# Performance work log

Measured on AMD Instinct MI355X. Metric: run time of the kernel, lower is better.

## Reference

```python
import math
import jax
import jax.numpy as jnp
from jax import lax

D_MODEL = 1024
BATCH = 4
SEQ = 8192
DEPTH = 2

CTX_LEN = 256
GRID_W = 64
D_MIX = D_MODEL
D_FF = 4 * D_MODEL
N_MOD = 6
EPS = 1e-6

HY_WIDTH = D_MIX // 4
HY_ORDER = 2
HY_SHORT = 3
HY_EMB = 33
HY_BANDS = (HY_EMB - 1) // 2
HY_FFN = 64
HY_TARGET = 1e-2
HY_FAST_PCT = 0.3
HY_SLOW_PCT = 1.5
HY_COLS = (HY_ORDER + 1) * HY_WIDTH
HY_FILT_OUT = 2 * HY_ORDER * HY_WIDTH

RET_DK = 64
RET_DV = 64
RET_HEADS = (D_MIX // 4) // RET_DV
RET_CHUNK = 128
RET_COLS = RET_HEADS * (2 * RET_DK + 2 * RET_DV)

MLA_V = 64
MLA_HEADS = (D_MIX // 2) // MLA_V
MLA_NOPE = 64
MLA_ROPE = 32
MLA_QK = MLA_NOPE + MLA_ROPE
MLA_Q_LORA = D_MODEL // 4
MLA_KV_LORA = D_MODEL // 8
MLA_COLS = MLA_Q_LORA + MLA_KV_LORA + MLA_ROPE
ROPE_BASE = 10000.0
ATTN_BLOCK = 128

IN_COLS = HY_COLS + RET_COLS + MLA_COLS


def rms_norm(x, gain):
    xf = x.astype(jnp.float32)
    y = xf * lax.rsqrt(jnp.mean(xf * xf, axis=-1, keepdims=True) + EPS)
    return (y * gain.astype(jnp.float32)).astype(x.dtype)


def modulate(x, gain, shift, scale):
    return rms_norm(x, gain) * (1 + scale) + shift


def ada_terms(cond, w, b):
    m = jax.nn.silu(cond) @ w + b
    return jnp.split(m[..., None, :], N_MOD, axis=-1)


def squared_relu_mlp(h, w1, w2):
    return jnp.square(jax.nn.relu(h @ w1)) @ w2


def short_conv(u, w, b):
    L = u.shape[1]
    pad = HY_SHORT // 2
    up = jnp.pad(u, ((0, 0), (pad, pad), (0, 0)))
    out = b
    for j in range(HY_SHORT):
        out = out + up[:, j:j + L] * w[j]
    return out


def hyena_filter_spectrum(L, w1, b1, sin_freq, w2, b2, w3):
    f32 = jnp.float32
    t = jnp.linspace(0.0, 1.0, L, dtype=f32)[:, None]
    bands = jnp.linspace(1e-4, HY_BANDS - 1, HY_BANDS, dtype=f32)[None, :]
    ang = (2.0 * math.pi / L) * jnp.arange(L, dtype=f32)[:, None] * bands
    z = jnp.concatenate([t, jnp.cos(ang), -jnp.sin(ang)], axis=-1)
    h = jnp.sin(sin_freq[0] * (z @ w1 + b1))
    h = jnp.sin(sin_freq[1] * (h @ w2 + b2))
    h = (h @ w3).reshape(L, 2, HY_ORDER, HY_WIDTH)
    max_decay = math.log(HY_TARGET) / HY_FAST_PCT
    min_decay = math.log(HY_TARGET) / HY_SLOW_PCT
    deltas = jnp.abs(jnp.linspace(min_decay, max_decay, HY_WIDTH, dtype=f32))
    h = h * jnp.exp(-t[:, :, None, None] * deltas)
    fwd, bwd = h[:, 0], h[:, 1]
    kern = jnp.concatenate([(fwd[0] + bwd[0])[None], fwd[1:], jnp.zeros_like(fwd[:1]), bwd[1:][::-1]], axis=0)
    kern = kern / jnp.sum(jnp.abs(kern), axis=0, keepdims=True)
    return jnp.fft.rfft(kern, axis=0)


def long_conv(z, kf, bias):
    L = z.shape[1]
    zf = z.astype(jnp.float32)
    y = jnp.fft.irfft(jnp.fft.rfft(zf, n=2 * L, axis=1) * kf, n=2 * L, axis=1)[:, :L]
    return (y + zf * bias).astype(z.dtype)


def hyena_mixer(u, conv_w, conv_b, w1, b1, sin_freq, w2, b2, w3, bias):
    f32 = jnp.float32
    L = u.shape[1]
    u = short_conv(u, conv_w, conv_b)
    x1, x2, v = jnp.split(u, 3, axis=-1)
    kf = hyena_filter_spectrum(L, w1.astype(f32), b1.astype(f32), sin_freq.astype(f32),
                               w2.astype(f32), b2.astype(f32), w3.astype(f32))
    bias = bias.astype(f32)
    z = x1 * long_conv(v, kf[:, 0], bias[0])
    return x2 * long_conv(z, kf[:, 1], bias[1])


def retention_heads(cols):
    B, L, _ = cols.shape
    hk, hv = RET_HEADS * RET_DK, RET_HEADS * RET_DV
    q, k, v, g = jnp.split(cols, [hk, 2 * hk, 2 * hk + hv], axis=-1)
    to_heads = lambda a, d: a.reshape(B, L, RET_HEADS, d).transpose(0, 2, 1, 3)
    return to_heads(q, RET_DK), to_heads(k, RET_DK) * RET_DK ** -0.5, to_heads(v, RET_DV), g


def retention_final_state(k, v, log_gamma):
    L = k.shape[2]
    w = jnp.exp(log_gamma[:, None] * (L - 1 - jnp.arange(L, dtype=jnp.float32)))
    return jnp.einsum('bhld,bhle,hl->bhde', k.astype(jnp.float32), v.astype(jnp.float32), w)


def retention_chunkwise(q, k, v, log_gamma, s0):
    f32 = jnp.float32
    B, H, L, dk = q.shape
    dv = v.shape[-1]
    C = RET_CHUNK
    N = L // C
    qc = q.astype(f32).reshape(B, H, N, C, dk)
    kc = k.astype(f32).reshape(B, H, N, C, dk)
    vc = v.astype(f32).reshape(B, H, N, C, dv)
    pos = jnp.arange(C, dtype=f32)
    lg = log_gamma[:, None]
    diff = pos[:, None] - pos[None, :]
    decay = jnp.where(diff >= 0, jnp.exp(lg[:, :, None] * jnp.maximum(diff, 0.0)), 0.0)
    scores = jnp.einsum('bhncd,bhnmd->bhncm', qc, kc) * decay[:, None]
    inner = jnp.einsum('bhncm,bhnme->bhnce', scores, vc)
    zeta = jnp.exp(lg * (C - 1 - pos))
    xi = jnp.exp(lg * (pos + 1))
    chunk_kv = jnp.einsum('bhnmd,bhnme,hm->nbhde', kc, vc, zeta)
    g_chunk = jnp.exp(log_gamma * C)[:, None, None]

    def step(s, kv):
        return g_chunk * s + kv, s

    _, s_prev = lax.scan(step, s0.astype(f32), chunk_kv)
    cross = jnp.einsum('bhncd,nbhde,hc->bhnce', qc, s_prev, xi)
    return (inner + cross).reshape(B, H, L, dv)


def retention_bidir(q, k, v, lg_f, lg_b, s_f, s_b):
    flip = lambda a: jnp.flip(a, axis=2)
    out_f = retention_chunkwise(q, k, v, lg_f, s_f)
    out_b = flip(retention_chunkwise(flip(q), flip(k), flip(v), lg_b, s_b))
    return out_f + out_b


def retention_output(o, g):
    B, H, L, dv = o.shape
    o = o * lax.rsqrt(jnp.mean(o * o, axis=-1, keepdims=True) + EPS)
    o = o.transpose(0, 2, 1, 3).reshape(B, L, H * dv).astype(g.dtype)
    return jax.nn.silu(g) * o


def axial_rope_tables(L, dtype):
    f32 = jnp.float32
    rows = L // GRID_W
    row = jnp.repeat(jnp.arange(rows), GRID_W).astype(f32)
    col = jnp.tile(jnp.arange(GRID_W), rows).astype(f32)
    n_freq = MLA_ROPE // 4
    inv = ROPE_BASE ** (-jnp.arange(n_freq, dtype=f32) / n_freq)
    ang_r = row[:, None] * inv
    ang_c = col[:, None] * inv
    return tuple(a[:, None, :].astype(dtype) for a in
                 (jnp.cos(ang_r), jnp.sin(ang_r), jnp.cos(ang_c), jnp.sin(ang_c)))


def rotate(x, cos, sin):
    x1, x2 = jnp.split(x, 2, axis=-1)
    return jnp.concatenate([x1 * cos - x2 * sin, x1 * sin + x2 * cos], axis=-1)


def apply_axial_rope(x, cos_r, sin_r, cos_c, sin_c):
    xr, xc = jnp.split(x, 2, axis=-1)
    return jnp.concatenate([rotate(xr, cos_r, sin_r), rotate(xc, cos_c, sin_c)], axis=-1)


def mla_split(cols):
    return jnp.split(cols, [MLA_Q_LORA, MLA_Q_LORA + MLA_KV_LORA], axis=-1)


def mla_queries(c_q, q_norm_g, w_uq, rope):
    B, L, _ = c_q.shape
    q = (rms_norm(c_q, q_norm_g) @ w_uq).reshape(B, L, MLA_HEADS, MLA_QK)
    q_nope, q_rope = q[..., :MLA_NOPE], q[..., MLA_NOPE:]
    if rope is not None:
        q_rope = apply_axial_rope(q_rope, *rope)
    return jnp.concatenate([q_nope, q_rope], axis=-1) * MLA_QK ** -0.5


def mla_keys_values(c_kv, k_rope, kv_norm_g, w_ukv, rope):
    B, L, _ = c_kv.shape
    kv = (rms_norm(c_kv, kv_norm_g) @ w_ukv).reshape(B, L, MLA_HEADS, MLA_NOPE + MLA_V)
    k_nope, v = kv[..., :MLA_NOPE], kv[..., MLA_NOPE:]
    k_rope = k_rope[:, :, None, :]
    if rope is not None:
        k_rope = apply_axial_rope(k_rope, *rope)
    k = jnp.concatenate([k_nope, jnp.broadcast_to(k_rope, (B, L, MLA_HEADS, MLA_ROPE))], axis=-1)
    return k, v


def block_softmax_attention(q, k, v):
    B, Lq, H, dq = q.shape
    nb = Lq // ATTN_BLOCK
    qb = jnp.moveaxis(q.reshape(B, nb, ATTN_BLOCK, H, dq), 1, 0)

    def one_block(qi):
        s = jnp.einsum('bqhd,bkhd->bhqk', qi, k, preferred_element_type=jnp.float32)
        p = jax.nn.softmax(s, axis=-1).astype(v.dtype)
        return jnp.einsum('bhqk,bkhd->bqhd', p, v)

    o = lax.map(one_block, qb)
    return jnp.moveaxis(o, 0, 1).reshape(B, Lq, H * v.shape[-1])


def trunk_layer(x, xc, c, c_ctx, rope, p, last):
    f32 = jnp.float32
    sh1, sc1, ga1, sh2, sc2, ga2 = ada_terms(c, p['w_ada'], p['b_ada'])
    csh1, csc1, cga1, csh2, csc2, cga2 = ada_terms(c_ctx, p['w_ada'], p['b_ada'])

    u = modulate(x, p['norm1_g'], sh1, sc1) @ p['w_in']
    uc = modulate(xc, p['norm1_g'], csh1, csc1) @ p['w_in']
    u_hy, u_ret, u_mla = jnp.split(u, [HY_COLS, HY_COLS + RET_COLS], axis=-1)
    uc_hy, uc_ret, uc_mla = jnp.split(uc, [HY_COLS, HY_COLS + RET_COLS], axis=-1)
    hy_params = (p['hy_conv_w'], p['hy_conv_b'], p['hy_ffn_w1'], p['hy_ffn_b1'], p['hy_sin_freq'],
                 p['hy_ffn_w2'], p['hy_ffn_b2'], p['hy_ffn_w3'], p['hy_bias'])

    hy = hyena_mixer(u_hy, *hy_params)

    lg = jnp.log1p(-jnp.exp(p['ret_log_decay'].astype(f32)))
    q, k, v, g = retention_heads(u_ret)
    cq, ck, cv, cg = retention_heads(uc_ret)
    s_f = retention_final_state(ck, cv, lg[0])
    s_b = retention_final_state(jnp.flip(ck, axis=2), jnp.flip(cv, axis=2), lg[1])
    ret = retention_output(retention_bidir(q, k, v, lg[0], lg[1], s_f, s_b), g)

    lcq, lckv, lkr = mla_split(u_mla)
    ccq, cckv, ckr = mla_split(uc_mla)
    k_ctx, v_ctx = mla_keys_values(cckv, ckr, p['mla_kv_norm_g'], p['mla_w_ukv'], None)
    k_lat, v_lat = mla_keys_values(lckv, lkr, p['mla_kv_norm_g'], p['mla_w_ukv'], rope)
    q_lat = mla_queries(lcq, p['mla_q_norm_g'], p['mla_w_uq'], rope)
    att = block_softmax_attention(q_lat, jnp.concatenate([k_lat, k_ctx], axis=1),
                                  jnp.concatenate([v_lat, v_ctx], axis=1))

    x = x + ga1 * (jnp.concatenate([hy, ret, att], axis=-1) @ p['w_out'])
    x = x + ga2 * squared_relu_mlp(modulate(x, p['norm2_g'], sh2, sc2), p['mlp_w1'], p['mlp_w2'])

    if not last:
        hy_c = hyena_mixer(uc_hy, *hy_params)
        zero = jnp.zeros_like(s_f)
# ... rest of the reference not shown
```

## Files before the change

kernel.hip:

```cpp
#include <hip/hip_runtime.h>
#include <hip/hip_cooperative_groups.h>
namespace cg = cooperative_groups;

#ifndef MULTI_LAUNCH
#define MULTI_LAUNCH 0
#endif

#define DI __device__ __forceinline__
#define NI __device__ __noinline__
typedef unsigned short u16;
typedef short bf16x8 __attribute__((ext_vector_type(8)));
typedef float f32x16 __attribute__((ext_vector_type(16)));
typedef __bf16 bf2_t __attribute__((ext_vector_type(2)));
typedef unsigned u32x4 __attribute__((ext_vector_type(4)));
#define MFMA32(a, b, c) __builtin_amdgcn_mfma_f32_32x32x16_bf16((a), (b), (c), 0, 0, 0)

constexpr int NB = 4, SEQ = 8192, LCTX = 256, DM = 1024, DFF = 4096;
constexpr int TLAT = NB * SEQ;
constexpr int TALL = TLAT + NB * LCTX;
constexpr int NIN = 2208, NINP = 2304;
constexpr int LKEY = SEQ + LCTX;
constexpr int NCH = 66;
constexpr int SMEM_BYTES = 73728;
#ifndef SUBSEL
// ... 17 lines not shown
constexpr size_t OFF_H2F = OFF_H + (size_t)TALL * 1024 * 2;
constexpr size_t OFF_H2C = OFF_H2F + (size_t)8192 * 64 * 4;
constexpr size_t OFF_KC = OFF_H2C + (size_t)256 * 64 * 4;
constexpr size_t OFF_BIG = OFF_KC + (size_t)2 * 256 * 512 * 4;
constexpr size_t OFF_UT = OFF_BIG;
constexpr size_t OFF_UTC = OFF_UT + (size_t)NB * 768 * SEQ * 2;
constexpr size_t OFF_RET = OFF_UTC + (size_t)NB * 768 * LCTX * 2;
constexpr size_t OFF_CQ = OFF_RET + (size_t)TALL * 1024 * 2;
constexpr size_t OFF_CKV = OFF_CQ + (size_t)TALL * 256 * 2;
constexpr size_t OFF_Q = OFF_CKV + (size_t)TALL * 128 * 2;
constexpr size_t OFF_KF = OFF_Q + (size_t)TALL * 768 * 2;
constexpr size_t OFF_VT = OFF_KF + (size_t)NB * 8 * LKEY * 96 * 2;
constexpr size_t OFF_ST = OFF_VT + (size_t)NB * 8 * 64 * LKEY * 2;
constexpr size_t OFF_KSPEC = OFF_ST + (size_t)2 * 16 * NCH * 4096 * 4;
constexpr size_t OFF_END = OFF_KSPEC + (size_t)2 * 256 * 2 * 8192 * 8;
constexpr size_t OFF_BAR = OFF_END;
constexpr size_t OFF_ACT = OFF_BIG;
static_assert(OFF_ACT + (size_t)TALL * 4096 * 2 <= OFF_END, "act fits");
static_assert(OFF_END + 16384 <= (size_t)536870912, "workspace");

struct Params {
  const float* in[27];
  float* out;
  char* ws;
};
enum { I_X = 0, I_C, I_CTX, I_CCTX, I_WADA, I_BADA, I_N1G, I_N2G, I_WIN, I_WOUT, I_HCW, I_HCB, I_HW1, I_HB1, I_HSF, I_HW2,
       I_HB2, I_HW3, I_HBIAS, I_RLD, I_QNG, I_WUQ, I_KVNG, I_WUKV, I_W1, I_W2, I_FNG };

DI int tidx() { int t = __builtin_amdgcn_workitem_id_x(); asm volatile("" : "+v"(t)); return t; }
DI u16 f2bf(float x) { return __builtin_bit_cast(u16, (__bf16)x); }
DI float bf2f(u16 v) { return __uint_as_float(((unsigned)v) << 16); }
DI unsigned pack2(float a, float b) { bf2_t v; v[0] = (__bf16)a; v[1] = (__bf16)b; return __builtin_bit_cast(unsigned, v); }
DI float wave_sum(float v) {
#pragma unroll
  for (int o = 32; o > 0; o >>= 1) v += __shfl_xor(v, o);
  return v;
}
DI int crow(int reg, int h) { return (reg & 3) + 8 * (reg >> 2) + 4 * h; }
DI float bfe(u32x4 v, int j) {
  unsigned w = v[j >> 1];
  return __uint_as_float((j & 1) ? (w & 0xffff0000u) : (w << 16));
}
DI u16 bfu(u32x4 v, int j) {
  unsigned w = v[j >> 1];
  return (u16)((j & 1) ? (w >> 16) : (w & 0xffffu));
}
DI float silu_f(float x) { return x / (1.f + __expf(-x)); }
DI void row_info(int row, int& b, int& t, int& key, int& cond) {
  if (row < TLAT) { b = row >> 13; t = row & 8191; key = t; cond = b; }
  else { int rc = row - TLAT; b = rc >> 8; t = rc & 255; key = SEQ + t; cond = 4; }
}
DI int chunk_row0(int b, int ci) { return ci < 2 ? TLAT + b * LCTX + ci * 128 : b * SEQ + (ci - 2) * 128; }
DI float rope_apply(const float2* __restrict__ tab, float val, int jj, int t) {
  float partner = __shfl_xor(val, 8);
  int pos = (jj & 16) ? 128 + (t & 63) : (t >> 6);
  float2 cs = tab[pos * 8 + (jj & 7)];
  return (jj & 8) ? (val * cs.x + partner * cs.y) : (val * cs.x - partner * cs.y);
}

DI void convT_item(const float* __restrict__ src, u16* __restrict__ dst, int K, int N, int Npad, const float* __restrict__ gain,
                   int item, float* tile, bool perm = false) {
  int ntn = Npad >> 6;
  int kt = item / ntn, nt = item - kt * ntn;
  int k0 = kt * 64, n0 = nt * 64;
  int c = tidx() & 63, q = tidx() >> 6;
#pragma unroll 4
  for (int i = 0; i < 16; i++) {
    int kk = i * 4 + q, n = n0 + c;
    float v = 0.f;
    if (n < N) { int sn = perm ? ((n & 511) >> 6) * 128 + (n >> 9) * 64 + (n & 63) : n; v = src[(size_t)(k0 + kk) * N + sn]; if (gain) v *= gain[k0 + kk]; }
    tile[kk * 65 + c] = v;
  }
  __syncthreads();
#pragma unroll 4
  for (int i = 0; i < 16; i++) {
    int nn = i * 4 + q;
    dst[(size_t)(n0 + nn) * K + k0 + c] = f2bf(tile[c * 65 + nn]);
  }
  __syncthreads();
}

DI void phase_s0(const Params& p, char* smem) {
  const int per_layer = 576 + 256 + 1024 + 1024 + 48 + 32;
  const int n_conv = 2 * per_layer, n_mod = 2 * 96, n_tw = 32 + 6;
  const int total = n_conv + n_mod + n_tw;
  for (int it = blockIdx.x; it < total; it += gridDim.x) {
    if (it < n_conv) {
      int l = it / per_layer, r = it - l * per_layer;
      char* wl = p.ws + OFF_W + (size_t)l * WL_SIZE;
      float* tile = (float*)smem;
      if (r < 576) convT_item(p.in[I_WIN] + (size_t)l * 1024 * NIN, (u16*)(wl + WL_WIN), 1024, NIN, NINP, nullptr, r, tile);
      else if ((r -= 576) < 256) convT_item(p.in[I_WOUT] + (size_t)l * 1024 * 1024, (u16*)(wl + WL_WOUT), 1024, 1024, 1024, nullptr, r, tile);
      else if ((r -= 256) < 1024) convT_item(p.in[I_W1] + (size_t)l * 1024 * 4096, (u16*)(wl + WL_W1), 1024, 4096, 4096, nullptr, r, tile);
      else if ((r -= 1024) < 1024) convT_item(p.in[I_W2] + (size_t)l * 4096 * 1024, (u16*)(wl + WL_W2), 4096, 1024, 1024, nullptr, r, tile);
      else if ((r -= 1024) < 48) convT_item(p.in[I_WUQ] + (size_t)l * 256 * 768, (u16*)(wl + WL_WUQ), 256, 768, 768, p.in[I_QNG] + l * 256, r, tile);
      else { r -= 48; convT_item(p.in[I_WUKV] + (size_t)l * 128 * 1024, (u16*)(wl + WL_WUKV), 128, 1024, 1024, p.in[I_KVNG] + l * 128, r, tile, true); }
    } else if (it < n_conv + n_mod) {
      int r = it - n_conv;
      int l = r / 96, n0 = (r - l * 96) * 64;
      float* sc = (float*)smem;
      float* red = sc + 5120;
      for (int i = tidx(); i < 5120; i += 256) {
        int rr = i >> 10, k = i & 1023;
        float cv = rr < 4 ? p.in[I_C][rr * 1024 + k] : p.in[I_CCTX][k];
        sc[i] = cv / (1.f + expf(-cv));
      }
      __syncthreads();
      int nn = tidx() & 63, kq = tidx() >> 6;
      float a0 = 0, a1 = 0, a2 = 0, a3 = 0, a4 = 0;
      const float* w = p.in[I_WADA] + ((size_t)l * 1024 + kq * 256) * 6144 + n0 + nn;
#pragma unroll 8
      for (int k = 0; k < 256; k++) {
        float wv = w[(size_t)k * 6144];
        int kk = kq * 256 + k;
        a0 += sc[kk] * wv; a1 += sc[1024 + kk] * wv; a2 += sc[2048 + kk] * wv; a3 += sc[3072 + kk] * wv; a4 += sc[4096 + kk] * wv;
      }
      red[(kq * 5 + 0) * 64 + nn] = a0; red[(kq * 5 + 1) * 64 + nn] = a1; red[(kq * 5 + 2) * 64 + nn] = a2;
      red[(kq * 5 + 3) * 64 + nn] = a3; red[(kq * 5 + 4) * 64 + nn] = a4;
      __syncthreads();
      if (tidx() < 64) {
        float* mod = (float*)(p.ws + OFF_MOD);
        float bb = p.in[I_BADA][l * 6144 + n0 + nn];
        for (int rr = 0; rr < 5; rr++) {
          float s = red[(0 * 5 + rr) * 64 + nn] + red[(1 * 5 + rr) * 64 + nn] + red[(2 * 5 + rr) * 64 + nn] + red[(3 * 5 + rr) * 64 + nn];
          mod[(size_t)(l * 5 + rr) * 6144 + n0 + nn] = s + bb;
        }
      }
      __syncthreads();
    } else {
      int q = it - n_conv - n_mod;
      if (q < 32) {
        int n = q * 256 + tidx();
        float sn, cs;
        sincospif((float)n / 8192.f, &sn, &cs);
        ((float2*)(p.ws + OFF_TW))[n] = make_float2(cs, -sn);
      } else {
        int e = (q - 32) * 256 + tidx();
        int pos = e >> 3, f = e & 7;
        float pv = pos < 128 ? (float)pos : (float)(pos - 128);
        float inv = powf(10000.f, -(float)f / 8.f);
        float sn, cs;
        sincosf(pv * inv, &sn, &cs);
        ((float2*)(p.ws + OFF_ROPE))[e] = make_float2(cs, sn);
      }
    }
  }
}

DI void filt_a_item(const Params& p, int l, int Lf, float* h2out, int pos) {
  int lane = tidx() & 63;
  float tpos = (float)pos / (float)(Lf - 1);
  float zval = 0.f;
  if (lane == 0) zval = tpos;
  else if (lane < 33) {
    int jj = (lane - 1) & 15;
    float band = 1e-4f + (float)jj * ((15.f - 1e-4f) / 15.f);
    float ang = ((float)(6.283185307179586 / (double)Lf)) * (float)pos * band;
    zval = lane < 17 ? cosf(ang) : -sinf(ang);
  }
  const float* w1 = p.in[I_HW1] + l * 33 * 64;
  const float* w2 = p.in[I_HW2] + l * 64 * 64;
  float acc = p.in[I_HB1][l * 64 + lane];
  for (int i = 0; i < 33; i++) acc += __shfl(zval, i) * w1[i * 64 + lane];
  float h1 = sinf(p.in[I_HSF][l * 128 + lane] * acc);
  float acc2 = p.in[I_HB2][l * 64 + lane];
  for (int i = 0; i < 64; i++) acc2 += __shfl(h1, i) * w2[i * 64 + lane];
  h2out[(size_t)pos * 64 + lane] = sinf(p.in[I_HSF][l * 128 + 64 + lane] * acc2);
}

DI void phase_norm(const Params& p, int l, int which, int nrows, bool with_filter) {
  const int lane = tidx() & 63, wid = tidx() >> 6;
  const bool first = (l == 0 && which == 1);
  const int n_norm = nrows >> 3;
  const int n_fa = with_filter ? (8192 / 4 + (l == 0 ? 256 / 4 : 0)) : 0;
  const float* gsrc = p.in[which == 1 ? I_N1G : I_N2G] + l * 1024;
  u16* H = (u16*)(p.ws + OFF_H);
  for (int it = blockIdx.x; it < n_norm + n_fa; it += gridDim.x) {
    if (it < n_norm) {
      int row = it * 8 + wid * 2;
      const float* src;
      int cond;
      if (row < TLAT) { src = (first ? p.in[I_X] : p.out) + (size_t)row * 1024; cond = row >> 13; }
      else { src = (first ? p.in[I_CTX] : (const float*)(p.ws + OFF_XC)) + (size_t)(row - TLAT) * 1024; cond = 4; }
      const float* m = (const float*)(p.ws + OFF_MOD) + (size_t)(l * 5 + cond) * 6144 + (which == 1 ? 0 : 3072);
      float4 v[8];
      float ssq0 = 0.f, ssq1 = 0.f;
#pragma unroll
      for (int i = 0; i < 4; i++) {
        v[i] = *(const float4*)(src + i * 256 + lane * 4);
        v[4 + i] = *(const float4*)(src + 1024 + i * 256 + lane * 4);
      }
#pragma unroll
      for (int i = 0; i < 4; i++) {
        ssq0 += v[i].x * v[i].x + v[i].y * v[i].y + v[i].z * v[i].z + v[i].w * v[i].w;
        ssq1 += v[4 + i].x * v[4 + i].x + v[4 + i].y * v[4 + i].y + v[4 + i].z * v[4 + i].z + v[4 + i].w * v[4 + i].w;
      }
      ssq0 = wave_sum(ssq0); ssq1 = wave_sum(ssq1);
      float rstd0 = rsqrtf(ssq0 * (1.f / 1024.f) + 1e-6f), rstd1 = rsqrtf(ssq1 * (1.f / 1024.f) + 1e-6f);
#pragma unroll
      for (int i = 0; i < 4; i++) {
        int col = i * 256 + lane * 4;
        float4 g = *(const float4*)(gsrc + col), sh = *(const float4*)(m + col), sc = *(const float4*)(m + 1024 + col);
        float gx = g.x * (1.f + sc.x), gy = g.y * (1.f + sc.y), gz = g.z * (1.f + sc.z), gw = g.w * (1.f + sc.w);
        *(uint2*)(H + (size_t)row * 1024 + col) = make_uint2(pack2(v[i].x * rstd0 * gx + sh.x, v[i].y * rstd0 * gy + sh.y),
                                                             pack2(v[i].z * rstd0 * gz + sh.z, v[i].w * rstd0 * gw + sh.w));
        *(uint2*)(H + (size_t)(row + 1) * 1024 + col) = make_uint2(pack2(v[4 + i].x * rstd1 * gx + sh.x, v[4 + i].y * rstd1 * gy + sh.y),
                                                                   pack2(v[4 + i].z * rstd1 * gz + sh.z, v[4 + i].w * rstd1 * gw + sh.w));
      }
    } else {
      int q = it - n_norm;
      if (q < 2048) filt_a_item(p, l, 8192, (float*)(p.ws + OFF_H2F), q * 4 + wid);
// ... 447 lines not shown
            float v = acc[reg] * rs[row - mt * 256];
            if (j >= 64) {
              int b, t, key, cond;
              row_info(row, b, t, key, cond);
              float vr = rope_apply((const float2*)(p.ws + OFF_ROPE), v, r, t);
              if (row < TLAT) v = vr;
            }
            Q[(size_t)row * 768 + col] = f2bf(v * qscale);
          }
        });
    } else if ((q -= n_uq) < n_ukv) {
      int mt = q >> 3, nt = q & 7;
      if (nt < 4) {
        if (SUB_ON(1)) gemm_tile<true, false, false>((const u16*)(p.ws + OFF_CKV), 128, (const u16*)(wl + WL_WUKV), 128, 128, mt * 256, nt * 128, nullptr, 0, smem,
          [&](int bm, int bn, const f32x16& acc, const float* rs) __attribute__((always_inline)) {
        const int lz_ = tidx() & 63, r = lz_ & 31, h = lz_ >> 5;
            int hd = bn >> 6, j = (bn & 63) + r;
#pragma unroll
            for (int reg = 0; reg < 16; reg++) {
              int row = bm + crow(reg, h), b, t, key, cond;
              row_info(row, b, t, key, cond);
              KF[((size_t)(b * 8 + hd) * LKEY + key) * 96 + j] = f2bf(acc[reg] * rs[row - mt * 256]);
            }
          });
      } else {
        if (SUB_ON(1)) gemm_tile<true, true, true>((const u16*)(p.ws + OFF_CKV), 128, (const u16*)(wl + WL_WUKV), 128, 128, mt * 256, nt * 128, nullptr, 0, smem,
          [&](int bm, int bn, const f32x16& acc, const float* rs) __attribute__((always_inline)) {
        const int lz_ = tidx() & 63, r = lz_ & 31, h = lz_ >> 5;
            int row = bm + r, b, t, key, cond;
            row_info(row, b, t, key, cond);
            float rr = rs[row - mt * 256];
            int hd = (bn - 512) >> 6, e0 = (bn - 512) & 63;
            u16* dstp = VT + ((size_t)(b * 8 + hd) * 64 + e0) * LKEY + key;
#pragma unroll
            for (int reg = 0; reg < 16; reg++) dstp[(size_t)crow(reg, h) * LKEY] = f2bf(acc[reg] * rr);
          });
      }
    } else if ((q -= n_ukv) < n_r1) {
      int bh = q / NCH, ci = q - bh * NCH;
      if (SUB_ON(2)) ret_kv_item(p, l, bh >> 2, bh & 3, ci, smem);
    } else if ((q -= n_r1) < n_ff) {
      if (SUB_ON(3)) filt_fft_item(p, l, q >> 8, q & 255, smem);
    } else {
      q -= n_ff;
      if (SUB_ON(4)) filt_ctx_item(p, l, q >> 8, q & 255, smem);
    }
  }
}

DI void phase_scan(const Params& p, int l) {
  float* ST = (float*)(p.ws + OFF_ST);
  for (int idx = blockIdx.x * 256 + tidx(); idx < 2 * 16 * 4096; idx += gridDim.x * 256) {
    int dir = idx >> 16, bh = (idx >> 12) & 15, el = idx & 4095, hh = bh & 3;
    float* base = ST + (size_t)((dir * 16 + bh) * NCH) * 4096 + el;
    float lg = log1pf(-expf(p.in[I_RLD][l * 8 + dir * 4 + hh]));
    float gC = expf(lg * 128.f);
    float s = 0.f;
    if (dir == 0) {
      for (int ci = 0; ci < NCH; ci++) { float tmp = base[(size_t)ci * 4096]; base[(size_t)ci * 4096] = s; s = gC * s + tmp; }
    } else {
      for (int ci = 1; ci >= 0; ci--) { float tmp = base[(size_t)ci * 4096]; base[(size_t)ci * 4096] = s; s = gC * s + tmp; }
      for (int ci = NCH - 1; ci >= 2; ci--) { float tmp = base[(size_t)ci * 4096]; base[(size_t)ci * 4096] = s; s = gC * s + tmp; }
    }
  }
}

DI void attn_item(const Params& p, int b, int hh, int qrow0, int key0, int nkeys, char* smem) {
  u16* Ks = (u16*)smem;
  u16* Vs = Ks + 64 * 104;
  const u16* Q = (const u16*)(p.ws + OFF_Q);
  const u16* KF = (const u16*)(p.ws + OFF_KF);
  const u16* VT = (const u16*)(p.ws + OFF_VT);
  u16* MIX = (u16*)(p.ws + OFF_H);
  int tid_o = tidx();
  asm volatile("" : "+v"(tid_o));
  const int tid = tid_o, lane = tid & 63, wid = tid >> 6, r = lane & 31, h = lane >> 5;
  const int qrow = qrow0 + wid * 32 + r;
  bf16x8 qf[6];
#pragma unroll
  for (int ks = 0; ks < 6; ks++) qf[ks] = *(const bf16x8*)(Q + (size_t)qrow * 768 + hh * 96 + ks * 16 + h * 8);
  f32x16 o0, o1;
#pragma unroll
  for (int e = 0; e < 16; e++) { o0[e] = 0.f; o1[e] = 0.f; }
  float m = -1e30f, lsum = 0.f;
  const u32x4* kbase = (const u32x4*)(KF + ((size_t)(b * 8 + hh) * LKEY + key0) * 96);
  const u16* vbase = VT + (size_t)(b * 8 + hh) * 64 * LKEY + key0;
  u32x4 rk[3], rv[2];
  const int nt = nkeys >> 6;
#define ATT_GLOAD(T)                                                                                                        \
  {                                                                                                                         \
    const int t_ = (T);                                                                                                     \
    _Pragma("unroll") for (int i = 0; i < 3; i++) rk[i] = kbase[(size_t)t_ * 768 + tid + 256 * i];                          \
    _Pragma("unroll") for (int i = 0; i < 2; i++) { int id = tid + 256 * i; rv[i] = *(const u32x4*)(vbase + (size_t)(id >> 3) * LKEY + t_ * 64 + (id & 7) * 8); } \
  }
  ATT_GLOAD(0)
  for (int t = 0; t < nt; t++) {
    __syncthreads();
#pragma unroll
    for (int i = 0; i < 3; i++) { int id = tid + 256 * i; int kr = id / 12, c = id - kr * 12; *(u32x4*)(Ks + kr * 104 + c * 8) = rk[i]; }
#pragma unroll
    for (int i = 0; i < 2; i++) { int id = tid + 256 * i; *(u32x4*)(Vs + (id >> 3) * 72 + (id & 7) * 8) = rv[i]; }
    __syncthreads();
    if (t + 1 < nt) ATT_GLOAD(t + 1)
    f32x16 s0, s1;
#pragma unroll
    for (int e = 0; e < 16; e++) { s0[e] = 0.f; s1[e] = 0.f; }
#pragma unroll
    for (int ks = 0; ks < 6; ks++) {
      bf16x8 k0 = *(const bf16x8*)(Ks + (r) * 104 + ks * 16 + h * 8);
      bf16x8 k1 = *(const bf16x8*)(Ks + (32 + r) * 104 + ks * 16 + h * 8);
      s0 = MFMA32(k0, qf[ks], s0);
      s1 = MFMA32(k1, qf[ks], s1);
    }
    float mx = s0[0];
#pragma unroll
    for (int e = 0; e < 16; e++) { mx = fmaxf(mx, s0[e]); mx = fmaxf(mx, s1[e]); }
    mx = fmaxf(mx, __shfl_xor(mx, 32));
    float mnew = fmaxf(m, mx);
    float alpha = __builtin_amdgcn_exp2f(m - mnew);
    float ps = 0.f;
#pragma unroll
    for (int e = 0; e < 16; e++) {
      s0[e] = __builtin_amdgcn_exp2f(s0[e] - mnew); ps += s0[e];
      s1[e] = __builtin_amdgcn_exp2f(s1[e] - mnew); ps += s1[e];
    }
    ps += __shfl_xor(ps, 32);
    lsum = lsum * alpha + ps;
    m = mnew;
#pragma unroll
    for (int e = 0; e < 16; e++) { o0[e] *= alpha; o1[e] *= alpha; }
#pragma unroll
    for (int kt2 = 0; kt2 < 2; kt2++) {
#pragma unroll
      for (int sx = 0; sx < 2; sx++) {
        u32x4 pw;
        if (kt2 == 0) {
          pw.x = pack2(s0[8 * sx + 0], s0[8 * sx + 1]); pw.y = pack2(s0[8 * sx + 2], s0[8 * sx + 3]);
          pw.z = pack2(s0[8 * sx + 4], s0[8 * sx + 5]); pw.w = pack2(s0[8 * sx + 6], s0[8 * sx + 7]);
        } else {
          pw.x = pack2(s1[8 * sx + 0], s1[8 * sx + 1]); pw.y = pack2(s1[8 * sx + 2], s1[8 * sx + 3]);
          pw.z = pack2(s1[8 * sx + 4], s1[8 * sx + 5]); pw.w = pack2(s1[8 * sx + 6], s1[8 * sx + 7]);
        }
        bf16x8 pb = __builtin_bit_cast(bf16x8, pw);
        int kb = kt2 * 32 + 16 * sx + 4 * h;
        {
          const u16* vp = Vs + (r) * 72 + kb;
          uint2 lo = *(const uint2*)vp, hi = *(const uint2*)(vp + 8);
          u32x4 vw = {lo.x, lo.y, hi.x, hi.y};
          o0 = MFMA32(__builtin_bit_cast(bf16x8, vw), pb, o0);
        }
        {
          const u16* vp = Vs + (32 + r) * 72 + kb;
          uint2 lo = *(const uint2*)vp, hi = *(const uint2*)(vp + 8);
          u32x4 vw = {lo.x, lo.y, hi.x, hi.y};
          o1 = MFMA32(__builtin_bit_cast(bf16x8, vw), pb, o1);
        }
      }
    }
  }
  const float inv = 1.f / lsum;
  u16* dst = MIX + (size_t)qrow * 1024 + 512 + hh * 64;
#pragma unroll
  for (int g = 0; g < 4; g++) {
    int e = 8 * g + 4 * h;
    *(uint2*)(dst + e) = make_uint2(pack2(o0[4 * g] * inv, o0[4 * g + 1] * inv), pack2(o0[4 * g + 2] * inv, o0[4 * g + 3] * inv));
    *(uint2*)(dst + 32 + e) = make_uint2(pack2(o1[4 * g] * inv, o1[4 * g + 1] * inv), pack2(o1[4 * g + 2] * inv, o1[4 * g + 3] * inv));
  }
  __syncthreads();
}

DI void ret_out_item(const Params& p, int l, int b, int hh, int ci, char* smem) {
  const u16* RET = (const u16*)(p.ws + OFF_RET);
  const float* ST = (const float*)(p.ws + OFF_ST);
  u16* MIX = (u16*)(p.ws + OFF_H);
  u16* Qs = (u16*)smem;
  u16* Ks = Qs + 128 * 72;
  u16* Ps = Qs;
  u16* VsT = Ks + 128 * 72;
  u16* SfT = VsT + 64 * 136;
  u16* SbT = SfT + 64 * 72;
  float* dmk = (float*)(SbT + 64 * 72);
  int tid_o = tidx();
  asm volatile("" : "+v"(tid_o));
  const int tid = tid_o, lane = tid & 63, wid = tid >> 6, r = lane & 31, h = lane >> 5;
  float lgf, lgb;
  ret_gammas(p, l, hh, lgf, lgb);
  const int row0 = chunk_row0(b, ci);
  { int d = tid - 128; dmk[tid] = d > 0 ? __expf(lgf * (float)d) : (d < 0 ? __expf(lgb * (float)(-d)) : 2.f); }
#pragma unroll 2
  for (int i = 0; i < 4; i++) {
    int id = tid + 256 * i, m = id >> 3, dc = id & 7;
    const u16* rp = RET + (size_t)(row0 + m) * 1024 + hh * 64 + dc * 8;
    *(uint4*)(Qs + m * 72 + dc * 8) = *(const uint4*)(rp);
    *(uint4*)(Ks + m * 72 + dc * 8) = *(const uint4*)(rp + 256);
    u32x4 vv = *(const u32x4*)(rp + 512);
#pragma unroll
    for (int j = 0; j < 8; j++) VsT[(dc * 8 + j) * 136 + m] = bfu(vv, j);
  }
  const float* Sf = ST + ((size_t)((0 * 4 + b) * 4 + hh) * NCH + ci) * 4096;
  const float* Sb = ST + ((size_t)((1 * 4 + b) * 4 + hh) * NCH + ci) * 4096;
#pragma unroll 2
  for (int i = 0; i < 16; i++) {
    int id = tid + 256 * i, d = id >> 6, e = id & 63;
    SfT[e * 72 + d] = f2bf(Sf[id]);
    SbT[e * 72 + d] = f2bf(Sb[id]);
  }
  __syncthreads();
  const int cw = wid * 32;
  f32x16 in0, in1, sc[4];
  {
    f32x16 cf0, cf1, cb0, cb1;
#pragma unroll
    for (int e = 0; e < 16; e++) { cf0[e] = cf1[e] = cb0[e] = cb1[e] = 0.f; }
#pragma unroll
    for (int ks = 0; ks < 4; ks++) {
      bf16x8 qa = *(const bf16x8*)(Qs + (cw + r) * 72 + ks * 16 + h * 8);
      cf0 = MFMA32(qa, *(const bf16x8*)(SfT + (r) * 72 + ks * 16 + h * 8), cf0);
      cf1 = MFMA32(qa, *(const bf16x8*)(SfT + (32 + r) * 72 + ks * 16 + h * 8), cf1);
      cb0 = MFMA32(qa, *(const bf16x8*)(SbT + (r) * 72 + ks * 16 + h * 8), cb0);
      cb1 = MFMA32(qa, *(const bf16x8*)(SbT + (32 + r) * 72 + ks * 16 + h * 8), cb1);
    }
#pragma unroll
    for (int reg = 0; reg < 16; reg++) {
      int c = cw + crow(reg, h);
      float xf = __expf(lgf * (float)(c + 1)), xb = __expf(lgb * (float)(128 - c));
      in0[reg] = xf * cf0[reg] + xb * cb0[reg];
      in1[reg] = xf * cf1[reg] + xb * cb1[reg];
    }
  }
#pragma unroll
  for (int e = 0; e < 16; e++) { sc[0][e] = sc[1][e] = sc[2][e] = sc[3][e] = 0.f; }
#pragma unroll
  for (int ks = 0; ks < 4; ks++) {
    bf16x8 qa = *(const bf16x8*)(Qs + (cw + r) * 72 + ks * 16 + h * 8);
#pragma unroll
    for (int mt = 0; mt < 4; mt++) sc[mt] = MFMA32(qa, *(const bf16x8*)(Ks + (mt * 32 + r) * 72 + ks * 16 + h * 8), sc[mt]);
  }
  __syncthreads();
#pragma unroll
  for (int mt = 0; mt < 4; mt++)
#pragma unroll
    for (int reg = 0; reg < 16; reg++) {
// ... 172 lines not shown
              *(uint2*)(y0 + 4 * j) = make_uint2(pack2(xa[0] * (ya[0] + va[0] * bias0), xa[1] * (ya[1] + va[1] * bias0)),
                                                 pack2(xa[2] * (ya[2] + va[2] * bias0), xa[3] * (ya[3] + va[3] * bias0)));
              *(uint2*)(y1 + 4 * j) = make_uint2(pack2(xb[0] * (yb[0] + vb[0] * bias0), xb[1] * (yb[1] + vb[1] * bias0)),
                                                 pack2(xb[2] * (yb[2] + vb[2] * bias0), xb[3] * (yb[3] + vb[3] * bias0)));
            }, tid);
  }
  {
    const int col = 256 + c;
    const float w0 = cw[col], w1 = cw[768 + col], w2 = cw[1536 + col], bs = cb[col];
    const float bias1 = p.in[I_HBIAS][(l * 2 + 1) * 256 + c];
    const u16* u0 = UT + (size_t)(b0 * 768 + col) * SEQ;
    const u16* u1 = UT + (size_t)(b1 * 768 + col) * SEQ;
    hy_conv(X, TW, KS + (size_t)(1 * 256 + c) * 2 * 8192, KS + (size_t)(1 * 256 + c) * 2 * 8192 + 8192,
            [&](int j, float (&zr)[4], float (&zi)[4]) __attribute__((always_inline)) { unpack4(y0 + 4 * j, zr); unpack4(y1 + 4 * j, zi); },
            [&](int j, const float (&ya)[4], const float (&yb)[4]) __attribute__((always_inline)) {
              float za[4], zb[4], xa[4], xb[4];
              unpack4(y0 + 4 * j, za); unpack4(y1 + 4 * j, zb);
              sconv4(u0, j, w0, w1, w2, bs, xa); sconv4(u1, j, w0, w1, w2, bs, xb);
              *(uint2*)(y0 + 4 * j) = make_uint2(pack2(xa[0] * (ya[0] + za[0] * bias1), xa[1] * (ya[1] + za[1] * bias1)),
                                                 pack2(xa[2] * (ya[2] + za[2] * bias1), xa[3] * (ya[3] + za[3] * bias1)));
              *(uint2*)(y1 + 4 * j) = make_uint2(pack2(xb[0] * (yb[0] + zb[0] * bias1), xb[1] * (yb[1] + zb[1] * bias1)),
                                                 pack2(xb[2] * (yb[2] + zb[2] * bias1), xb[3] * (yb[3] + zb[3] * bias1)));
            }, tid);
  }
}

DI void hyena_ctx_item(const Params& p, int l, int b, int c, char* smem) {
  float* k0s = (float*)smem;
  float* k1s = k0s + 512;
  float* vs = k1s + 512;
  float* zs = vs + 256;
  const float* KC = (const float*)(p.ws + OFF_KC);
  const u16* UTC = (const u16*)(p.ws + OFF_UTC);
  u16* MIX = (u16*)(p.ws + OFF_H);
  int tid_o = tidx();
  asm volatile("" : "+v"(tid_o));
  const int n = tid_o;
  const float* cw = p.in[I_HCW] + l * 3 * 768;
  const float* cb = p.in[I_HCB] + l * 768;
  k0s[n] = KC[(size_t)(0 * 256 + c) * 512 + n]; k0s[256 + n] = KC[(size_t)(0 * 256 + c) * 512 + 256 + n];
  k1s[n] = KC[(size_t)(1 * 256 + c) * 512 + n]; k1s[256 + n] = KC[(size_t)(1 * 256 + c) * 512 + 256 + n];
  float v = sconv_at(UTC + (size_t)(b * 768 + 512 + c) * LCTX, n, LCTX, cw[512 + c], cw[768 + 512 + c], cw[1536 + 512 + c], cb[512 + c]);
  float x1 = sconv_at(UTC + (size_t)(b * 768 + c) * LCTX, n, LCTX, cw[c], cw[768 + c], cw[1536 + c], cb[c]);
  float x2 = sconv_at(UTC + (size_t)(b * 768 + 256 + c) * LCTX, n, LCTX, cw[256 + c], cw[768 + 256 + c], cw[1536 + 256 + c], cb[256 + c]);
  vs[n] = v;
  __syncthreads();
  float a = 0.f;
  for (int s = 0; s < 256; s++) a += k0s[n - s + 256] * vs[s];
  float z = x1 * (a + v * p.in[I_HBIAS][(l * 2 + 0) * 256 + c]);
  zs[n] = z;
  __syncthreads();
  float a2 = 0.f;
  for (int s = 0; s < 256; s++) a2 += k1s[n - s + 256] * zs[s];
  float y = x2 * (a2 + z * p.in[I_HBIAS][(l * 2 + 1) * 256 + c]);
  MIX[(size_t)(TLAT + b * LCTX + n) * 1024 + c] = f2bf(y);
  __syncthreads();
}

DI void phase_p4(const Params& p, int l, char* smem, int submask = 15) {
  const int n_al = 2048, n_ac = (l == 0 ? 64 : 0), n_hy = 512, n_r3 = (l == 0 ? 16 * NCH : 16 * 64), n_hc = (l == 0 ? 1024 : 0);
  const int total = n_al + n_ac + n_hy + n_r3 + n_hc;
  for (int it = blockIdx.x; it < total; it += gridDim.x) {
    int q = it;
    if (q < n_al) {
      int b = q >> 9, hh = (q >> 6) & 7, qb = q & 63;
      if (SUB_ON(0) && (submask & 1)) attn_item(p, b, hh, b * SEQ + qb * 128, 0, LKEY, smem);
    } else if ((q -= n_al) < n_ac) {
      int b = q >> 4, hh = (q >> 1) & 7, qb = q & 1;
      if (SUB_ON(0) && (submask & 1)) attn_item(p, b, hh, TLAT + b * LCTX + qb * 128, SEQ, LCTX, smem);
    } else if ((q -= n_ac) < n_hy) {
      if (SUB_ON(1) && (submask & 2)) hyena_item(p, l, q >> 1, q & 1, smem);
    } else if ((q -= n_hy) < n_r3) {
      int bh, ci;
      if (l == 0) { bh = q / NCH; ci = q - bh * NCH; } else { bh = q >> 6; ci = 2 + (q & 63); }
      if (SUB_ON(2) && (submask & 4)) ret_out_item(p, l, bh >> 2, bh & 3, ci, smem);
    } else {
      q -= n_r3;
      if (SUB_ON(3) && (submask & 8)) hyena_ctx_item(p, l, q >> 8, q & 255, smem);
    }
  }
}

DI void phase_res_gemm(const Params& p, int l, int which  , char* smem) {
  const int lane = tidx() & 63, r = lane & 31, h = lane >> 5;
  const int nmt = (l == 0 ? 132 : 128);
  const char* wl = p.ws + OFF_W + (size_t)l * WL_SIZE;
  const u16* A = (const u16*)(p.ws + (which == 1 ? OFF_H : OFF_ACT));
  const int K = which == 1 ? 1024 : 4096;
  const u16* Bt = (const u16*)(wl + (which == 1 ? WL_WOUT : WL_W2));
  const bool first = (l == 0 && which == 1);
  const float* mod = (const float*)(p.ws + OFF_MOD);
  float* XC = (float*)(p.ws + OFF_XC);
  const int total = nmt * 8;
  for (int it = blockIdx.x; it < total; it += gridDim.x) {
    int mt = it >> 3, nt = it & 7;
    int m0 = mt * 256;
    const u16* at = nullptr;
    if (which == 1 && m0 < TLAT) at = (const u16*)(p.ws + OFF_CQ) + (size_t)((m0 >> 13) * 256) * SEQ + (m0 & 8191);
    int cond = m0 < TLAT ? (m0 >> 13) : 4;
    const float* ga = mod + (size_t)(l * 5 + cond) * 6144 + (which == 1 ? 2048 : 5120);
    const float* src; float* dst;
    if (m0 < TLAT) { src = first ? p.in[I_X] : p.out; dst = p.out; }
    else { src = (first ? p.in[I_CTX] : XC) - (size_t)TLAT * 1024; dst = XC - (size_t)TLAT * 1024; }
    gemm_tile<false, false, false>(A, K, Bt, K, K, m0, nt * 128, at, 8, smem,
      [&](int bm, int bn, const f32x16& acc, const float*) __attribute__((always_inline)) {
        const int lz_ = tidx() & 63, r = lz_ & 31, h = lz_ >> 5;
        int col = bn + r;
        float g = ga[col];
#pragma unroll
        for (int reg = 0; reg < 16; reg++) {
          size_t idx = (size_t)(bm + crow(reg, h)) * 1024 + col;
          dst[idx] = src[idx] + g * acc[reg];
        }
      });
  }
}

DI void phase_mlp1(const Params& p, int l, char* smem) {
  const int lane = tidx() & 63, r = lane & 31, h = lane >> 5;
  const int nmt = (l == 0 ? 132 : 128);
  const u16* A = (const u16*)(p.ws + OFF_H);
  const u16* Bt = (const u16*)(p.ws + OFF_W + (size_t)l * WL_SIZE + WL_W1);
  u16* ACT = (u16*)(p.ws + OFF_ACT);
  const int total = nmt * 32;
  for (int it = blockIdx.x; it < total; it += gridDim.x) {
    int mt = it >> 5, nt = it & 31;
    gemm_tile<false, false, false>(A, 1024, Bt, 1024, 1024, mt * 256, nt * 128, nullptr, 0, smem,
      [&](int bm, int bn, const f32x16& acc, const float*) __attribute__((always_inline)) {
        const int lz_ = tidx() & 63, r = lz_ & 31, h = lz_ >> 5;
        int col = bn + r;
#pragma unroll
        for (int reg = 0; reg < 16; reg++) {
          float v = fmaxf(acc[reg], 0.f);
          ACT[(size_t)(bm + crow(reg, h)) * 4096 + col] = f2bf(v * v);
        }
      });
  }
}

DI void phase_final(const Params& p) {
  const int lane = tidx() & 63, wid = tidx() >> 6;
  const float* g = p.in[I_FNG];
  for (int it = blockIdx.x; it < TLAT / 8; it += gridDim.x) {
    float* row = p.out + (size_t)(it * 8 + wid * 2) * 1024;
    float4 v[8];
    float ssq0 = 0.f, ssq1 = 0.f;
#pragma unroll
    for (int i = 0; i < 4; i++) { v[i] = *(const float4*)(row + i * 256 + lane * 4); v[4 + i] = *(const float4*)(row + 1024 + i * 256 + lane * 4); }
#pragma unroll
    for (int i = 0; i < 4; i++) {
      ssq0 += v[i].x * v[i].x + v[i].y * v[i].y + v[i].z * v[i].z + v[i].w * v[i].w;
      ssq1 += v[4 + i].x * v[4 + i].x + v[4 + i].y * v[4 + i].y + v[4 + i].z * v[4 + i].z + v[4 + i].w * v[4 + i].w;
    }
    ssq0 = wave_sum(ssq0); ssq1 = wave_sum(ssq1);
    float r0 = rsqrtf(ssq0 * (1.f / 1024.f) + 1e-6f), r1 = rsqrtf(ssq1 * (1.f / 1024.f) + 1e-6f);
#pragma unroll
    for (int i = 0; i < 4; i++) {
      float4 gg = *(const float4*)(g + i * 256 + lane * 4);
      *(float4*)(row + i * 256 + lane * 4) = make_float4(v[i].x * r0 * gg.x, v[i].y * r0 * gg.y, v[i].z * r0 * gg.z, v[i].w * r0 * gg.w);
      *(float4*)(row + 1024 + i * 256 + lane * 4) = make_float4(v[4 + i].x * r1 * gg.x, v[4 + i].y * r1 * gg.y, v[4 + i].z * r1 * gg.z, v[4 + i].w * r1 * gg.w);
    }
  }
}


#define XB_TMO      128
#define XB_XCNT(j)  (256  + 64 * (j))
#define XB_XSUB(j)  (1280 + 64 * (j))
#define XB_XGEN(j)  (2304 + 64 * (j))
#define XB_TOP      3328
#define XB_TOPGEN   3392
#define XCD_BAR_WORDS 3456
#define XB_SPIN_CAP (1u << 22)
#define LAS __attribute__((address_space(3)))
DI unsigned xb_ld(unsigned* p) { return __hip_atomic_load(p, __ATOMIC_RELAXED, __HIP_MEMORY_SCOPE_AGENT); }
DI unsigned xb_add(unsigned* p, unsigned v) { return __hip_atomic_fetch_add(p, v, __ATOMIC_RELAXED, __HIP_MEMORY_SCOPE_AGENT); }
DI unsigned xb_xcc_id() { return (unsigned)__builtin_amdgcn_s_getreg((3 << 11) | 20) & 0xFu; }
#define XB_SPIN(cond, bar) do { unsigned _sp = 0; while (cond) { __builtin_amdgcn_s_sleep(1); \
    if ((++_sp & 255u) == 0u) { if (xb_ld(&(bar)[XB_TMO])) break; if (_sp > XB_SPIN_CAP) { atomicAdd(&(bar)[XB_TMO], 1u); break; } } } } while (0)
struct XcdBarrier { unsigned* bar; unsigned x; volatile LAS unsigned* st; };
DI XcdBarrier xcd_barrier_post(unsigned* bar, volatile LAS unsigned* st) {
  XcdBarrier b; b.bar = bar; b.x = xb_xcc_id(); b.st = st;
  if (threadIdx.x == 0) (void)xb_add(&bar[XB_XCNT(b.x)], 1u);
  return b;
}
DI void xcd_barrier_complete(unsigned* bar, unsigned x, unsigned& nloc, unsigned& nx) {
  const unsigned G = gridDim.x * gridDim.y * gridDim.z;
  unsigned sum, cnt, mine, sp = 0u;
  for (;;) {
    sum = 0u; cnt = 0u; mine = 0u;
#pragma unroll
    for (unsigned j = 0; j < 16; ++j) { const unsigned c = xb_ld(&bar[XB_XCNT(j)]); sum += c; cnt += (c > 0u) ? 1u : 0u; mine = (j == x) ? c : mine; }
    if (sum == G) break;
    __builtin_amdgcn_s_sleep(1);
    if ((++sp & 255u) == 0u) { if (xb_ld(&bar[XB_TMO])) break; if (sp > XB_SPIN_CAP) { atomicAdd(&bar[XB_TMO], 1u); break; } }
  }
  nloc = mine > 0u ? mine : 1u; nx = cnt > 0u ? cnt : 1u;
// ... 104 lines not shown
```

Measured before the change: 6.583 ms.

## Double-buffer attention K/V tiles, lazy softmax rescale, split-K context residual GEMM

The attention loop now double-buffers K/V in shared memory with a single barrier per tile and prefetches two tiles ahead. The online softmax rescales only when the running max grows by more than 8 (in log2 units), and the cross-lane sum reduction moves out of the loop. The layer-0 output-projection residual GEMM for the context rows is split-K across 16 chunks and accumulated with atomics into XC, which phase s0 pre-copies from ctx. This aims to hide load latency, cut per-tile softmax work and shrink the tail imbalance of the context tiles, at the cost of more LDS and atomic traffic.

```diff
diff --git a/kernel.hip b/kernel.hip
--- a/kernel.hip
+++ b/kernel.hip
@@ -123,8 +123,8 @@
 
 DI void phase_s0(const Params& p, char* smem) {
   const int per_layer = 576 + 256 + 1024 + 1024 + 48 + 32;
-  const int n_conv = 2 * per_layer, n_mod = 2 * 96, n_tw = 32 + 6;
-  const int total = n_conv + n_mod + n_tw;
+  const int n_conv = 2 * per_layer, n_mod = 2 * 96, n_tw = 32 + 6, n_cp = 1024;
+  const int total = n_conv + n_mod + n_tw + n_cp;
   for (int it = blockIdx.x; it < total; it += gridDim.x) {
     if (it < n_conv) {
       int l = it / per_layer, r = it - l * per_layer;
@@ -168,6 +168,9 @@
         }
       }
       __syncthreads();
+    } else if (it >= n_conv + n_mod + n_tw) {
+      int e = (it - n_conv - n_mod - n_tw) * 256 + tidx();
+      ((float4*)(p.ws + OFF_XC))[e] = ((const float4*)p.in[I_CTX])[e];
     } else {
       int q = it - n_conv - n_mod;
       if (q < 32) {
@@ -781,7 +784,7 @@
   f32x16 o0, o1;
 #pragma unroll
   for (int e = 0; e < 16; e++) { o0[e] = 0.f; o1[e] = 0.f; }
-  float m = -1e30f, lsum = 0.f;
+  float m = 0.f, lsum = 0.f;
   const u32x4* kbase = (const u32x4*)(KF + ((size_t)(b * 8 + hh) * LKEY + key0) * 96);
   const u16* vbase = VT + (size_t)(b * 8 + hh) * 64 * LKEY + key0;
   u32x4 rk[3], rv[2];
@@ -792,22 +795,32 @@
     _Pragma("unroll") for (int i = 0; i < 3; i++) rk[i] = kbase[(size_t)t_ * 768 + tid + 256 * i];                          \
     _Pragma("unroll") for (int i = 0; i < 2; i++) { int id = tid + 256 * i; rv[i] = *(const u32x4*)(vbase + (size_t)(id >> 3) * LKEY + t_ * 64 + (id & 7) * 8); } \
   }
+#define ATT_LWRITE(T)                                                                                                       \
+  {                                                                                                                         \
+    u16* Kd = Ks + ((T) & 1) * (64 * 104 + 64 * 72);                                                                        \
+    u16* Vd = Kd + 64 * 104;                                                                                                \
+    _Pragma("unroll") for (int i = 0; i < 3; i++) { int id = tid + 256 * i; int kr = id / 12, c = id - kr * 12; *(u32x4*)(Kd + kr * 104 + c * 8) = rk[i]; } \
+    _Pragma("unroll") for (int i = 0; i < 2; i++) { int id = tid + 256 * i; *(u32x4*)(Vd + (id >> 3) * 72 + (id & 7) * 8) = rv[i]; } \
+  }
   ATT_GLOAD(0)
+  ATT_LWRITE(0)
+  if (nt > 1) ATT_GLOAD(1)
+  __syncthreads();
   for (int t = 0; t < nt; t++) {
-    __syncthreads();
-#pragma unroll
-    for (int i = 0; i < 3; i++) { int id = tid + 256 * i; int kr = id / 12, c = id - kr * 12; *(u32x4*)(Ks + kr * 104 + c * 8) = rk[i]; }
-#pragma unroll
-    for (int i = 0; i < 2; i++) { int id = tid + 256 * i; *(u32x4*)(Vs + (id >> 3) * 72 + (id & 7) * 8) = rv[i]; }
-    __syncthreads();
-    if (t + 1 < nt) ATT_GLOAD(t + 1)
+    if (t + 1 < nt) {
+      ATT_LWRITE(t + 1)
+      if (t + 2 < nt) ATT_GLOAD(t + 2)
+    }
+    __builtin_amdgcn_sched_barrier(0);
+    const u16* Kc = Ks + (t & 1) * (64 * 104 + 64 * 72);
+    const u16* Vc = Kc + 64 * 104;
     f32x16 s0, s1;
 #pragma unroll
     for (int e = 0; e < 16; e++) { s0[e] = 0.f; s1[e] = 0.f; }
 #pragma unroll
     for (int ks = 0; ks < 6; ks++) {
-      bf16x8 k0 = *(const bf16x8*)(Ks + (r) * 104 + ks * 16 + h * 8);
-      bf16x8 k1 = *(const bf16x8*)(Ks + (32 + r) * 104 + ks * 16 + h * 8);
+      bf16x8 k0 = *(const bf16x8*)(Kc + (r) * 104 + ks * 16 + h * 8);
+      bf16x8 k1 = *(const bf16x8*)(Kc + (32 + r) * 104 + ks * 16 + h * 8);
       s0 = MFMA32(k0, qf[ks], s0);
       s1 = MFMA32(k1, qf[ks], s1);
     }
@@ -815,19 +828,21 @@
 #pragma unroll
     for (int e = 0; e < 16; e++) { mx = fmaxf(mx, s0[e]); mx = fmaxf(mx, s1[e]); }
     mx = fmaxf(mx, __shfl_xor(mx, 32));
-    float mnew = fmaxf(m, mx);
-    float alpha = __builtin_amdgcn_exp2f(m - mnew);
+    float d = (t == 0 || mx - m > 8.f) ? (mx - m) : 0.f;
+    if (__any(d != 0.f)) {
+      float alpha = __builtin_amdgcn_exp2f(-d);
+      lsum *= alpha;
+#pragma unroll
+      for (int e = 0; e < 16; e++) { o0[e] *= alpha; o1[e] *= alpha; }
+      m += d;
+    }
     float ps = 0.f;
 #pragma unroll
     for (int e = 0; e < 16; e++) {
-      s0[e] = __builtin_amdgcn_exp2f(s0[e] - mnew); ps += s0[e];
-      s1[e] = __builtin_amdgcn_exp2f(s1[e] - mnew); ps += s1[e];
-    }
-    ps += __shfl_xor(ps, 32);
-    lsum = lsum * alpha + ps;
-    m = mnew;
-#pragma unroll
-    for (int e = 0; e < 16; e++) { o0[e] *= alpha; o1[e] *= alpha; }
+      s0[e] = __builtin_amdgcn_exp2f(s0[e] - m); ps += s0[e];
+      s1[e] = __builtin_amdgcn_exp2f(s1[e] - m); ps += s1[e];
+    }
+    lsum += ps;
 #pragma unroll
     for (int kt2 = 0; kt2 < 2; kt2++) {
 #pragma unroll
@@ -843,20 +858,24 @@
         bf16x8 pb = __builtin_bit_cast(bf16x8, pw);
         int kb = kt2 * 32 + 16 * sx + 4 * h;
         {
-          const u16* vp = Vs + (r) * 72 + kb;
+          const u16* vp = Vc + (r) * 72 + kb;
           uint2 lo = *(const uint2*)vp, hi = *(const uint2*)(vp + 8);
           u32x4 vw = {lo.x, lo.y, hi.x, hi.y};
           o0 = MFMA32(__builtin_bit_cast(bf16x8, vw), pb, o0);
         }
         {
-          const u16* vp = Vs + (32 + r) * 72 + kb;
+          const u16* vp = Vc + (32 + r) * 72 + kb;
           uint2 lo = *(const uint2*)vp, hi = *(const uint2*)(vp + 8);
           u32x4 vw = {lo.x, lo.y, hi.x, hi.y};
           o1 = MFMA32(__builtin_bit_cast(bf16x8, vw), pb, o1);
         }
       }
     }
-  }
+    __syncthreads();
+  }
+#undef ATT_LWRITE
+#undef ATT_GLOAD
+  lsum += __shfl_xor(lsum, 32);
   const float inv = 1.f / lsum;
   u16* dst = MIX + (size_t)qrow * 1024 + 512 + hh * 64;
 #pragma unroll
@@ -1195,8 +1214,6 @@
 }
 
 DI void phase_res_gemm(const Params& p, int l, int which  , char* smem) {
-  const int lane = tidx() & 63, r = lane & 31, h = lane >> 5;
-  const int nmt = (l == 0 ? 132 : 128);
   const char* wl = p.ws + OFF_W + (size_t)l * WL_SIZE;
   const u16* A = (const u16*)(p.ws + (which == 1 ? OFF_H : OFF_ACT));
   const int K = which == 1 ? 1024 : 4096;
@@ -1204,28 +1221,43 @@
   const bool first = (l == 0 && which == 1);
   const float* mod = (const float*)(p.ws + OFF_MOD);
   float* XC = (float*)(p.ws + OFF_XC);
-  const int total = nmt * 8;
-  for (int it = blockIdx.x; it < total; it += gridDim.x) {
-    int mt = it >> 3, nt = it & 7;
-    int m0 = mt * 256;
-    const u16* at = nullptr;
-    if (which == 1 && m0 < TLAT) at = (const u16*)(p.ws + OFF_CQ) + (size_t)((m0 >> 13) * 256) * SEQ + (m0 & 8191);
-    int cond = m0 < TLAT ? (m0 >> 13) : 4;
-    const float* ga = mod + (size_t)(l * 5 + cond) * 6144 + (which == 1 ? 2048 : 5120);
-    const float* src; float* dst;
-    if (m0 < TLAT) { src = first ? p.in[I_X] : p.out; dst = p.out; }
-    else { src = (first ? p.in[I_CTX] : XC) - (size_t)TLAT * 1024; dst = XC - (size_t)TLAT * 1024; }
-    gemm_tile<false, false, false>(A, K, Bt, K, K, m0, nt * 128, at, 8, smem,
-      [&](int bm, int bn, const f32x16& acc, const float*) __attribute__((always_inline)) {
-        const int lz_ = tidx() & 63, r = lz_ & 31, h = lz_ >> 5;
-        int col = bn + r;
-        float g = ga[col];
-#pragma unroll
-        for (int reg = 0; reg < 16; reg++) {
-          size_t idx = (size_t)(bm + crow(reg, h)) * 1024 + col;
-          dst[idx] = src[idx] + g * acc[reg];
-        }
-      });
+  const int n_lat = 128 * 8, n_split = (l == 0 ? 32 * 16 : 0);
+  for (int it = blockIdx.x; it < n_lat + n_split; it += gridDim.x) {
+    if (it < n_lat) {
+      int mt = it >> 3, nt = it & 7;
+      int m0 = mt * 256;
+      const u16* at = nullptr;
+      if (which == 1) at = (const u16*)(p.ws + OFF_CQ) + (size_t)((m0 >> 13) * 256) * SEQ + (m0 & 8191);
+      const float* ga = mod + (size_t)(l * 5 + (m0 >> 13)) * 6144 + (which == 1 ? 2048 : 5120);
+      const float* src = first ? p.in[I_X] : p.out;
+      float* dst = p.out;
+      gemm_tile<false, false, false>(A, K, Bt, K, K, m0, nt * 128, at, 8, smem,
+        [&](int bm, int bn, const f32x16& acc, const float*) __attribute__((always_inline)) {
+          const int lz_ = tidx() & 63, r = lz_ & 31, h = lz_ >> 5;
+          int col = bn + r;
+          float g = ga[col];
+#pragma unroll
+          for (int reg = 0; reg < 16; reg++) {
+            size_t idx = (size_t)(bm + crow(reg, h)) * 1024 + col;
+            dst[idx] = src[idx] + g * acc[reg];
+          }
+        });
+    } else {
+      int q = it - n_lat;
+      int tile = q >> 4, kc = q & 15;
+      int mt = 128 + (tile >> 3), nt = tile & 7;
+      int kchunk = K >> 4, k0 = kc * kchunk;
+      const float* ga = mod + (size_t)(l * 5 + 4) * 6144 + (which == 1 ? 2048 : 5120);
+      float* dst = XC - (size_t)TLAT * 1024;
+      gemm_tile<false, false, false>(A + k0, K, Bt + k0, K, kchunk, mt * 256, nt * 128, nullptr, 0, smem,
+        [&](int bm, int bn, const f32x16& acc, const float*) __attribute__((always_inline)) {
+          const int lz_ = tidx() & 63, r = lz_ & 31, h = lz_ >> 5;
+          int col = bn + r;
+          float g = ga[col];
+#pragma unroll
+          for (int reg = 0; reg < 16; reg++) unsafeAtomicAdd(dst + (size_t)(bm + crow(reg, h)) * 1024 + col, g * acc[reg]);
+        });
+    }
   }
 }
 
```

New measurement: 6.354 ms. 1.04x faster.
